# Kernel optimization log

Measured on AMD Instinct MI355X. Metric: run time of the kernel, lower is better.

## Reference

```python
"""Two-layer hybrid autoregressive decoder trunk with post-LN DeepNorm residuals.
Layer 0 (even): one combined input projection feeds two parallel head groups:
  A = multi-scale causal mean pooling (PoolFormer style, windows 2/4/8/16, pool(x) - x)
  B = multi-scale retention (RetNet, chunkwise recurrent form, rotary relative phase)
  whose outputs are concatenated into one output projection; then a PEER channel mixer.
Layer 1 (odd): HGRN2 gated linear recurrence with state expansion (chunkwise form),
  then a PEER channel mixer.
Each sub-layer: h <- LayerNorm(alpha * h + sublayer(h)).
Input x: (BATCH, SEQ, D_MODEL) float32. Output: (BATCH, SEQ, D_MODEL).
"""
import jax
import jax.numpy as jnp
from jax import lax

D_MODEL = 1024
BATCH = 8
SEQ = 4096
DEPTH = 2

POOL_WINDOWS = (2, 4, 8, 16)
N_POOL_GROUPS = len(POOL_WINDOWS)
POOL_WIDTH = D_MODEL // 2
POOL_GROUP = POOL_WIDTH // N_POOL_GROUPS
RET_HEADS = 4
RET_QK_DIM = 64
RET_V_DIM = 128
RET_WIDTH = RET_HEADS * RET_V_DIM
RET_CHUNK = 128
ROPE_BASE = 10000.0
AB_SPLITS = (POOL_WIDTH,
             POOL_WIDTH + RET_HEADS * RET_QK_DIM,
             POOL_WIDTH + 2 * RET_HEADS * RET_QK_DIM,
             POOL_WIDTH + 2 * RET_HEADS * RET_QK_DIM + RET_WIDTH)
AB_IN = POOL_WIDTH + 2 * RET_HEADS * RET_QK_DIM + 2 * RET_WIDTH
AB_OUT_IN = POOL_WIDTH + RET_WIDTH
HGRN_HEADS = 8
HGRN_EXPAND = 128
HGRN_FDIM = HGRN_HEADS * HGRN_EXPAND
HGRN_V_DIM = D_MODEL // HGRN_HEADS
HGRN_CHUNK = 32
C_SPLITS = (HGRN_FDIM, 2 * HGRN_FDIM, 2 * HGRN_FDIM + D_MODEL)
C_IN = 2 * HGRN_FDIM + 2 * D_MODEL
PEER_HEADS = 8
PEER_NKEYS = 128
PEER_EXPERTS = PEER_NKEYS * PEER_NKEYS
PEER_KEY_DIM = 256
PEER_HALF = PEER_KEY_DIM // 2
PEER_TOPK = 16
PEER_BLOCK = 128
DN_ALPHA = (2 * DEPTH) ** 0.25
DN_BETA = (8 * DEPTH) ** -0.25
LN_EPS = 1e-5
N_EVEN = (DEPTH + 1) // 2
N_ODD = DEPTH // 2


def layer_norm(x, g, b):
    xf = x.astype(jnp.float32)
    mu = xf.mean(-1, keepdims=True)
    var = jnp.square(xf - mu).mean(-1, keepdims=True)
    return ((xf - mu) * lax.rsqrt(var + LN_EPS) * g + b).astype(x.dtype)


def head_layernorm(o, g):
    B_, S_, H, d = o.shape
    mu = o.mean(-1, keepdims=True)
    var = jnp.square(o - mu).mean(-1, keepdims=True)
    return ((o - mu) * lax.rsqrt(var + LN_EPS)).reshape(B_, S_, H * d) * g


def head_rmsnorm(o, g):
    B_, S_, H, d = o.shape
    y = o * lax.rsqrt(jnp.square(o).mean(-1, keepdims=True) + LN_EPS)
    return y.reshape(B_, S_, H * d) * g


def to_chunks(t, chunk, heads):
    B_, S_ = t.shape[0], t.shape[1]
    t = t.astype(jnp.float32).reshape(B_, S_ // chunk, chunk, heads, -1)
    return t.transpose(1, 0, 3, 2, 4)


def from_chunks(t):
    N, B_, H, C, d = t.shape
    return t.transpose(1, 0, 3, 2, 4).reshape(B_, N * C, H, d)


def pool_mixer(u, pool_w, pool_scale):
    B_, S_, _ = u.shape
    ug = u.astype(jnp.float32).reshape(B_, S_, N_POOL_GROUPS, POOL_GROUP)
    count = jnp.arange(1, S_ + 1, dtype=jnp.float32)
    outs = []
    for gi, w in enumerate(POOL_WINDOWS):
        xg = ug[:, :, gi]
        cs = jnp.cumsum(xg, axis=1)
        lagged = jnp.pad(cs, ((0, 0), (w, 0), (0, 0)))[:, :S_]
        mean = (cs - lagged) / jnp.minimum(count, float(w))[None, :, None]
        outs.append(mean - xg)
    p = jnp.stack(outs, axis=2).astype(u.dtype)
    y = jnp.einsum('bsgc,gcd->bsgd', p, pool_w).reshape(B_, S_, POOL_WIDTH)
    return y * pool_scale


def rotary(x, pos):
    half = x.shape[-1] // 2
    inv = 1.0 / (ROPE_BASE ** jnp.linspace(0.0, 1.0, half, dtype=jnp.float32))
    ang = pos[:, None] * inv[None, :]
    cos = jnp.cos(ang)[None, :, None, :]
    sin = jnp.sin(ang)[None, :, None, :]
    xf = x.astype(jnp.float32)
    x1, x2 = xf[..., :half], xf[..., half:]
    return jnp.concatenate([x1 * cos - x2 * sin, x2 * cos + x1 * sin], axis=-1)


def retention(q, k, v):
    C = RET_CHUNK
    H = q.shape[2]
    log_gamma = jnp.log1p(-jnp.exp2(-5.0 - jnp.arange(H, dtype=jnp.float32)))
    idx = jnp.arange(C, dtype=jnp.float32)
    diff = idx[:, None] - idx[None, :]
    dmask = jnp.where(diff >= 0, jnp.exp(log_gamma[:, None, None] * jnp.maximum(diff, 0.0)), 0.0)
    q_decay = jnp.exp(log_gamma[:, None] * (idx[None, :] + 1.0))[None, :, :, None]
    k_decay = jnp.exp(log_gamma[:, None] * (C - 1.0 - idx[None, :]))[None, :, :, None]
    chunk_decay = jnp.exp(log_gamma * C)[None, :, None, None]
    qc, kc, vc = to_chunks(q, C, H), to_chunks(k, C, H), to_chunks(v, C, H)
    scores = jnp.einsum('nbhcd,nbhsd->nbhcs', qc, kc) * dmask
    intra = jnp.einsum('nbhcs,nbhse->nbhce', scores, vc)

    def step(state, inp):
        q_n, k_n, v_n = inp
        cross = jnp.einsum('bhcd,bhde->bhce', q_n, state) * q_decay
        state = state * chunk_decay + jnp.einsum('bhsd,bhse->bhde', k_n * k_decay, v_n)
        return state, cross

    state0 = jnp.zeros((q.shape[0], H, q.shape[3], v.shape[3]), jnp.float32)
    _, cross = lax.scan(step, state0, (qc, kc, vc))
    return from_chunks(intra + cross)


def hgrn2_chunkwise(q, k, v, logf):
    C, H = HGRN_CHUNK, HGRN_HEADS
    qc, kc, vc, lc = (to_chunks(t, C, H) for t in (q, k, v, logf))
    b = jnp.cumsum(lc, axis=3)
    b_last = b[:, :, :, -1:, :]
    q_in = qc * jnp.exp(b)
    k_in = kc * jnp.exp(-b)
    k_out = kc * jnp.exp(b_last - b)
    causal = jnp.tril(jnp.ones((C, C), dtype=bool))
    scores = jnp.where(causal, jnp.einsum('nbhcd,nbhsd->nbhcs', q_in, k_in), 0.0)
    intra = jnp.einsum('nbhcs,nbhse->nbhce', scores, vc)
    chunk_decay = jnp.exp(b_last[:, :, :, 0, :])

    def step(state, inp):
        q_n, k_n, v_n, d_n = inp
        cross = jnp.einsum('bhcd,bhde->bhce', q_n, state)
        state = state * d_n[..., None] + jnp.einsum('bhsd,bhse->bhde', k_n, v_n)
        return state, cross

    state0 = jnp.zeros((q.shape[0], H, HGRN_EXPAND, HGRN_V_DIM), jnp.float32)
    _, cross = lax.scan(step, state0, (q_in, k_out, vc, chunk_decay))
    return from_chunks(intra + cross)


def mixer_ab(x, w_in, pool_w, pool_scale, ret_norm_g, w_out):
    B_, S_, _ = x.shape
    h = x @ w_in
    u, q, k, v, g = jnp.split(h, AB_SPLITS, axis=-1)
    y_a = pool_mixer(u, pool_w, pool_scale)
    pos = jnp.arange(S_, dtype=jnp.float32)
    q = rotary(q.reshape(B_, S_, RET_HEADS, RET_QK_DIM), pos)
    k = rotary(k.reshape(B_, S_, RET_HEADS, RET_QK_DIM), pos) * (RET_QK_DIM ** -0.5)
    o = retention(q, k, v.reshape(B_, S_, RET_HEADS, RET_V_DIM))
    y_b = head_layernorm(o, ret_norm_g) * jax.nn.silu(g.astype(jnp.float32))
    y = jnp.concatenate([y_a.astype(x.dtype), y_b.astype(x.dtype)], axis=-1)
    return y @ w_out


def mixer_c(x, w_in, lower_bound, norm_g, w_out):
    h = x @ w_in
    q, fz, i, g = jnp.split(h, C_SPLITS, axis=-1)
    f = lower_bound + (1.0 - lower_bound) * jax.nn.sigmoid(fz.astype(jnp.float32))
    o = hgrn2_chunkwise(q, 1.0 - f, i, jnp.log(f))
    y = head_rmsnorm(o, norm_g) * jax.nn.silu(g.astype(jnp.float32))
    return y.astype(x.dtype) @ w_out


def peer(x, w_q, sub_keys, u_tab, v_tab):
    B_, S_, D = x.shape
    xb = x.reshape((B_ * S_) // PEER_BLOCK, PEER_BLOCK, D)
    kk = PEER_TOPK * PEER_TOPK

    def block(xt):
        T = xt.shape[0]
        q = (xt @ w_q).reshape(T, PEER_HEADS, 2, PEER_HALF)
        s = jnp.einsum('thpd,hpkd->thpk', q, sub_keys).astype(jnp.float32)
        s_top, i_top = lax.top_k(s, PEER_TOPK)
        cand = (s_top[:, :, 0, :, None] + s_top[:, :, 1, None, :]).reshape(T, PEER_HEADS, kk)
        cand_id = (i_top[:, :, 0, :, None] * PEER_NKEYS + i_top[:, :, 1, None, :]).reshape(T, PEER_HEADS, kk)
        best, pos = lax.top_k(cand, PEER_TOPK)
        eid = jnp.take_along_axis(cand_id, pos, axis=-1)
        gate = jax.nn.softmax(best, axis=-1)
        u_sel = jnp.take(u_tab, eid, axis=0)
        v_sel = jnp.take(v_tab, eid, axis=0)
        act = jax.nn.gelu(jnp.einsum('td,thkd->thk', xt, u_sel).astype(jnp.float32), approximate=False)
        coef = (gate * act).astype(xt.dtype)
        return jnp.einsum('thk,thkd->td', coef, v_sel)

    return lax.map(block, xb).reshape(B_, S_, D)


def setup_inputs(seed: int = 0) -> dict:
    key = jax.random.key(seed)
    ks = jax.random.split(key, 16)

    def nrm(k, shape, scale):
        return jax.random.normal(k, shape, jnp.float32) * scale

    return {
        "x": nrm(ks[0], (BATCH, SEQ, D_MODEL), 1.0),
        "ab_w_in": nrm(ks[1], (N_EVEN, D_MODEL, AB_IN), D_MODEL ** -0.5),
        "pool_w": nrm(ks[2], (N_EVEN, N_POOL_GROUPS, POOL_GROUP, POOL_GROUP), POOL_GROUP ** -0.5),
        "pool_scale": 1.0 + nrm(ks[3], (N_EVEN, POOL_WIDTH), 0.02),
        "ret_norm_g": 1.0 + nrm(ks[4], (N_EVEN, RET_WIDTH), 0.02),
        "ab_w_out": nrm(ks[5], (N_EVEN, AB_OUT_IN, D_MODEL), AB_OUT_IN ** -0.5 * DN_BETA),
        "c_w_in": nrm(ks[6], (N_ODD, D_MODEL, C_IN), D_MODEL ** -0.5),
        "hgrn_lb": nrm(ks[7], (DEPTH, HGRN_FDIM), 0.1),
        "hgrn_norm_g": 1.0 + nrm(ks[8], (N_ODD, HGRN_HEADS * HGRN_V_DIM), 0.02),
        "c_w_out": nrm(ks[9], (N_ODD, D_MODEL, D_MODEL), D_MODEL ** -0.5 * DN_BETA),
        "peer_w_q": nrm(ks[10], (DEPTH, D_MODEL, PEER_HEADS * PEER_KEY_DIM), D_MODEL ** -0.5),
        "peer_sub_keys": nrm(ks[11], (DEPTH, PEER_HEADS, 2, PEER_NKEYS, PEER_HALF), PEER_HALF ** -0.5),
        "peer_u": nrm(ks[12], (DEPTH, PEER_EXPERTS, D_MODEL), D_MODEL ** -0.5),
        "peer_v": nrm(ks[13], (DEPTH, PEER_EXPERTS, D_MODEL), PEER_HEADS ** -0.5 * DN_BETA),
        "ln_g": 1.0 + nrm(ks[14], (DEPTH, 2, D_MODEL), 0.02),
        "ln_b": nrm(ks[15], (DEPTH, 2, D_MODEL), 0.02),
    }


def reference(x, ab_w_in, pool_w, pool_scale, ret_norm_g, ab_w_out, c_w_in, hgrn_lb,
              hgrn_norm_g, c_w_out, peer_w_q, peer_sub_keys, peer_u, peer_v, ln_g, ln_b):
    lb_p = jax.nn.softmax(hgrn_lb.astype(jnp.float32), axis=0)
    lower_bounds = jnp.cumsum(lb_p, axis=0) - lb_p[0]
    h = x
    for layer in range(DEPTH):
        j = layer // 2
        if layer % 2 == 0:
            mix = mixer_ab(h, ab_w_in[j], pool_w[j], pool_scale[j], ret_norm_g[j], ab_w_out[j])
        else:
            mix = mixer_c(h, c_w_in[j], lower_bounds[layer], hgrn_norm_g[j], c_w_out[j])
        h = layer_norm(DN_ALPHA * h + mix.astype(h.dtype), ln_g[layer, 0], ln_b[layer, 0])
        ffn = peer(h, peer_w_q[layer], peer_sub_keys[layer], peer_u[layer], peer_v[layer])
        h = layer_norm(DN_ALPHA * h + ffn.astype(h.dtype), ln_g[layer, 1], ln_b[layer, 1])
    return h
```

## Files before the change

### kernel.hip

```cpp
#include <hip/hip_runtime.h>
#include <cstdio>
#include <cstdint>

#ifndef MK_N_LAUNCHES
#define MK_N_LAUNCHES 1
#endif
constexpr int NPHASE = 21;
#ifndef DUP_MASK
#define DUP_MASK 0u
#endif
constexpr int N_LAUNCHES = MK_N_LAUNCHES;

constexpr int BATCH = 8, SEQ = 4096, D = 1024, T = BATCH * SEQ;
constexpr int AB_IN = 2048, C_IN = 4096, NEXP = 16384;
constexpr float LN_EPS = 1e-5f;
constexpr float ALPHA = 1.41421356237309515f;
constexpr int NWAVES = 8, NTHR = 512;

constexpr size_t MiB = 1u << 20;
constexpr size_t WS_CTL = 0, CTL_ZERO_BYTES = 1 * MiB;
constexpr size_t WS_LB = 1 * MiB;
constexpr size_t WS_ROPE = 2 * MiB;
constexpr size_t WS_WABIN = 4 * MiB;
constexpr size_t WS_WABOUT = 8 * MiB;
constexpr size_t WS_WCIN = 10 * MiB;
constexpr size_t WS_WCOUT = 18 * MiB;
constexpr size_t WS_WQ = 20 * MiB;
constexpr size_t WS_KEYS = 28 * MiB;
constexpr size_t WS_DQU = 29 * MiB;
constexpr size_t WS_DQV = 29 * MiB + 131072;
constexpr size_t WS_U8 = 32 * MiB;
constexpr size_t WS_V8 = 64 * MiB;
constexpr size_t WS_POOLWT = 30 * MiB;
constexpr size_t WS_XB = 96 * MiB;
constexpr size_t WS_H0 = 160 * MiB;
constexpr size_t WS_LST = 288 * MiB;
constexpr size_t WS_Y = 320 * MiB;
constexpr size_t WS_H1 = 384 * MiB;
constexpr size_t WS_EID = 448 * MiB;
constexpr size_t WS_GATE = 464 * MiB;
constexpr size_t WS_CQ = 160 * MiB, WS_CK = 224 * MiB, WS_CV = 288 * MiB, WS_CG = 352 * MiB;
constexpr size_t WS_O = 416 * MiB;
constexpr size_t WS_Y2 = 160 * MiB;
constexpr size_t WS_Q1 = 224 * MiB;
constexpr size_t WS_DEC = 480 * MiB;
constexpr size_t WS_END = 484 * MiB;

constexpr int CW_BAR = 4096;
constexpr int LDS_BYTES = 147456;
constexpr int MISC_OFF = LDS_BYTES - 128;

#define GAS __attribute__((address_space(1)))
#define LAS __attribute__((address_space(3)))
typedef unsigned short bf16;
typedef unsigned v4u __attribute__((ext_vector_type(4)));
typedef unsigned v2u __attribute__((ext_vector_type(2)));
typedef float f32x4 __attribute__((ext_vector_type(4)));
typedef GAS unsigned gu32;
typedef short bf16x8 __attribute__((ext_vector_type(8)));
typedef float f32x16 __attribute__((ext_vector_type(16)));
#define RLX_AGENT __ATOMIC_RELAXED, __HIP_MEMORY_SCOPE_AGENT
#define LDS_WAIT() asm volatile("s_waitcnt lgkmcnt(0)" ::: "memory")
__device__ __forceinline__ unsigned f2bf(float f) { unsigned u = __builtin_bit_cast(unsigned, f); return (u + 0x7fffu + ((u >> 16) & 1u)) >> 16; }
__device__ __forceinline__ unsigned pk2(float lo, float hi) { return f2bf(lo) | (f2bf(hi) << 16); }
__device__ __forceinline__ float bf2f(unsigned b) { return __builtin_bit_cast(float, b << 16); }
__device__ __forceinline__ float bflo(unsigned w) { return __builtin_bit_cast(float, w << 16); }
__device__ __forceinline__ float bfhi(unsigned w) { return __builtin_bit_cast(float, w & 0xffff0000u); }
__device__ __forceinline__ float wave_sum(float v) {
#pragma unroll
    for (int o = 1; o < 64; o <<= 1) v += __shfl_xor(v, o);
    return v;
}

#define XB_TMO      128
#define XB_XCNT(j)  (256  + 64 * (j))
#define XB_XSUB(j)  (1280 + 64 * (j))
#define XB_XGEN(j)  (2304 + 64 * (j))
#define XB_TOP      3328
#define XB_TOPGEN   3392
#define XCD_BAR_WORDS 3456
#define XB_SPIN_CAP (1u << 21)
__device__ __forceinline__ unsigned xb_ld(unsigned* p)              { return __hip_atomic_load(p, __ATOMIC_RELAXED, __HIP_MEMORY_SCOPE_AGENT); }
__device__ __forceinline__ unsigned xb_add(unsigned* p, unsigned v) { return __hip_atomic_fetch_add(p, v, __ATOMIC_RELAXED, __HIP_MEMORY_SCOPE_AGENT); }
__device__ __forceinline__ unsigned xb_xcc_id() { return (unsigned)__builtin_amdgcn_s_getreg((3 << 11) | 20) & 0xFu; }
#define XB_SPIN(cond, bar) do { unsigned _sp = 0; while (cond) { __builtin_amdgcn_s_sleep(1); \
    if ((++_sp & 255u) == 0u) { if (xb_ld(&(bar)[XB_TMO])) break; if (_sp > XB_SPIN_CAP) { atomicAdd(&(bar)[XB_TMO], 1u); break; } } } } while (0)
struct XcdBarrier { unsigned* bar; unsigned x; volatile LAS unsigned* st; };
__device__ __forceinline__ XcdBarrier xcd_barrier_post(unsigned* bar, volatile LAS unsigned* st) {
    XcdBarrier b; b.bar = bar; b.x = xb_xcc_id(); b.st = st;
    if (threadIdx.x == 0) (void)xb_add(&bar[XB_XCNT(b.x)], 1u);
    return b;
}
// ... 848 lines not shown
            const float gt = (k < 64) ? __shfl(g0, k) : __shfl(g1, k - 64);
            const GAS f32x4* ur = (const GAS f32x4*)(U + (size_t)e * D) + lane;
            float dot = 0.f;
#pragma unroll
            for (int j = 0; j < 4; ++j) { const f32x4 u = ur[64 * j]; dot += (x[j].x * u.x + x[j].y * u.y) + (x[j].z * u.z + x[j].w * u.w); }
            dot = wave_sum(dot);
            const float a = 0.5f * dot * (1.f + erff(dot * 0.70710678118654752f));
            const float cf = gt * a;
            const GAS f32x4* vr = (const GAS f32x4*)(V + (size_t)e * D) + lane;
#pragma unroll
            for (int j = 0; j < 4; ++j) { const f32x4 v = vr[64 * j]; acc[j] += cf * v; }
        }
        float s = 0.f;
#pragma unroll
        for (int j = 0; j < 4; ++j) { acc[j] = ALPHA * x[j] + acc[j]; s += (acc[j].x + acc[j].y) + (acc[j].z + acc[j].w); }
        const float mean = wave_sum(s) * (1.f / D); float s2 = 0.f;
#pragma unroll
        for (int j = 0; j < 4; ++j) { acc[j] = acc[j] - mean; s2 += (acc[j].x * acc[j].x + acc[j].y * acc[j].y) + (acc[j].z * acc[j].z + acc[j].w * acc[j].w); }
        const float rstd = 1.f / sqrtf(wave_sum(s2) * (1.f / D) + LN_EPS);
#pragma unroll
        for (int j = 0; j < 4; ++j) { const f32x4 gg = *((const GAS f32x4*)g + lane + 64 * j), b4 = *((const GAS f32x4*)bb + lane + 64 * j);
            const f32x4 o = acc[j] * rstd * gg + b4;
            if (FINAL) *((GAS f32x4*)(Of + (size_t)t * D) + lane + 64 * j) = o;
            else { v2u w; w.x = pk2(o.x, o.y); w.y = pk2(o.z, o.w); *((GAS v2u*)(Ob + (size_t)t * D) + lane + 64 * j) = w; } }
    }
}

typedef float f32x2 __attribute__((ext_vector_type(2)));
__device__ __forceinline__ void phase_convert_tables(const float* U, const float* V, unsigned char* ws) {
    const int tid = threadIdx.x, lane = tid & 63, wave = tid >> 6;
    const int gw = blockIdx.x * NWAVES + wave, NGW = gridDim.x * NWAVES;
    for (int row = gw; row < 4 * NEXP; row += NGW) {
        const bool isv = row >= 2 * NEXP; const int r = row & (2 * NEXP - 1);
        const GAS f32x4* src = (const GAS f32x4*)((isv ? V : U) + (size_t)r * D) + lane;
        f32x4 v[4]; float m = 0.f;
#pragma unroll
        for (int j = 0; j < 4; ++j) { v[j] = src[64 * j]; m = fmaxf(fmaxf(m, fmaxf(fabsf(v[j].x), fabsf(v[j].y))), fmaxf(fabsf(v[j].z), fabsf(v[j].w))); }
#pragma unroll
        for (int o = 1; o < 64; o <<= 1) m = fmaxf(m, __shfl_xor(m, o));
        m = fmaxf(m, 1e-30f);
        const float sc = 7.f / m;
        unsigned w0 = 0u, w1 = 0u;
#define Q4(x) fminf(fmaxf((x) * sc, -6.f), 6.f)
        w0 = __builtin_amdgcn_cvt_scalef32_pk_fp4_f32(w0, Q4(v[0].x), Q4(v[0].y), 1.0f, 0); w0 = __builtin_amdgcn_cvt_scalef32_pk_fp4_f32(w0, Q4(v[0].z), Q4(v[0].w), 1.0f, 1);
        w0 = __builtin_amdgcn_cvt_scalef32_pk_fp4_f32(w0, Q4(v[1].x), Q4(v[1].y), 1.0f, 2); w0 = __builtin_amdgcn_cvt_scalef32_pk_fp4_f32(w0, Q4(v[1].z), Q4(v[1].w), 1.0f, 3);
        w1 = __builtin_amdgcn_cvt_scalef32_pk_fp4_f32(w1, Q4(v[2].x), Q4(v[2].y), 1.0f, 0); w1 = __builtin_amdgcn_cvt_scalef32_pk_fp4_f32(w1, Q4(v[2].z), Q4(v[2].w), 1.0f, 1);
        w1 = __builtin_amdgcn_cvt_scalef32_pk_fp4_f32(w1, Q4(v[3].x), Q4(v[3].y), 1.0f, 2); w1 = __builtin_amdgcn_cvt_scalef32_pk_fp4_f32(w1, Q4(v[3].z), Q4(v[3].w), 1.0f, 3);
#undef Q4
        *((GAS v2u*)(ws + (isv ? WS_V8 : WS_U8) + (size_t)r * 512) + lane) = (v2u){w0, w1};
        if (lane == 0) ((float*)(ws + (isv ? WS_DQV : WS_DQU)))[r] = m * (1.f / 7.f);
    }
}
__host__ __device__ constexpr int rev4(int i) { return ((i & 1) << 3) | ((i & 2) << 1) | ((i & 4) >> 1) | ((i & 8) >> 3); }
#define FMA2(a, b, c) __builtin_elementwise_fma((a), (b), (c))
#define CVT8(w, hi) __builtin_amdgcn_cvt_pk_f32_fp8((int)(w), (hi))
template <bool FINAL, int MODE  >
__device__ __forceinline__ void phase_gather8(const bf16* X, const int* EID, float* GATE, const unsigned char* U8, const unsigned char* V8, const float* DQU, const float* DQV,
                                              const float* g, const float* bb, bf16* Ob, float* Of) {
    const int tid = threadIdx.x, lane = tid & 63, wave = tid >> 6;
    const int gw = blockIdx.x * NWAVES + wave, NGW = gridDim.x * NWAVES;
    const bool b0 = (lane & 1) != 0, b1 = (lane & 2) != 0, b2 = (lane & 4) != 0, b3 = (lane & 8) != 0; const int myrow = lane >> 4;
    for (int t = gw; t < T; t += NGW) {
        f32x2 x[8];
#pragma unroll
        for (int j = 0; j < 4; ++j) { const v2u w = *((const GAS v2u*)(X + (size_t)t * D) + lane + 64 * j);
            x[2 * j] = (f32x2){bflo(w.x), bfhi(w.x)}; x[2 * j + 1] = (f32x2){bflo(w.y), bfhi(w.y)}; }
        const int e0 = EID[(size_t)t * 128 + lane], e1 = EID[(size_t)t * 128 + 64 + lane];
        const float gt0 = GATE[(size_t)t * 128 + lane], gt1 = GATE[(size_t)t * 128 + 64 + lane];
        const float dqu0 = DQU[e0], dqu1 = DQU[e1], dqv0 = DQV[e0], dqv1 = DQV[e1];
        float act0 = 0.f, act1 = 0.f;
// ... 68 lines not shown
    const int tid = threadIdx.x;
    const bf16* CQ = (const bf16*)(ws + WS_CQ); const bf16* CK = (const bf16*)(ws + WS_CK); const bf16* CV = (const bf16*)(ws + WS_CV); bf16* O = (bf16*)(ws + WS_O);
    LAS float* fL = (LAS float*)lds;
    LAS float* kL = fL + 4096; LAS float* qL = kL + 4096;
    LAS float* vL = qL + 4096;
    LAS float* part = vL + 1024;
    for (int item = blockIdx.x; item < 256; item += gridDim.x) {
        const int es = item & 3, h = (item >> 2) & 7, b = item >> 5;
        const int e = tid & 31, dg = tid >> 5;
        float S[8];
#pragma unroll
        for (int j = 0; j < 8; ++j) S[j] = 0.f;
        for (int blk = 0; blk < SEQ / 32; ++blk) {
            const size_t t0 = (size_t)b * SEQ + blk * 32;
            for (int idx = tid; idx < 4096; idx += NTHR) { const int s = idx >> 7, d = idx & 127; const size_t o = (t0 + s) * D + h * 128 + d;
                const float kk = bf2f(CK[o]); kL[idx] = kk; fL[idx] = 1.f - kk; qL[idx] = bf2f(CQ[o]); }
            for (int idx = tid; idx < 1024; idx += NTHR) { const int s = idx >> 5, ee = idx & 31; vL[idx] = bf2f(CV[(t0 + s) * D + h * 128 + es * 32 + ee]); }
            __syncthreads();
            for (int s = 0; s < 32; ++s) { const float v = vL[s * 32 + e]; float po = 0.f;
#pragma unroll
                for (int j = 0; j < 8; ++j) { const int d = dg * 8 + j; S[j] = fL[s * 128 + d] * S[j] + kL[s * 128 + d] * v; po += qL[s * 128 + d] * S[j]; }
                part[(s * 16 + dg) * 32 + e] = po; }
            __syncthreads();
            for (int idx = tid; idx < 1024; idx += NTHR) { const int s = idx >> 5, ee = idx & 31; float o = 0.f;
#pragma unroll
                for (int g = 0; g < 16; ++g) o += part[(s * 16 + g) * 32 + ee];
                O[(t0 + s) * D + h * 128 + es * 32 + ee] = (bf16)f2bf(o); }
            __syncthreads();
        }
    }
}


#define GROW(i_, tab, ereg, lsel) w[i_] = *((const GAS v2u*)((tab) + (size_t)__builtin_amdgcn_readlane((ereg), (lsel)) * 512) + lane)
#define CVT4(wd, bs) __builtin_amdgcn_cvt_scalef32_pk_f32_fp4((wd), 1.0f, (bs))
__device__ __forceinline__ void phase_gather_u(const bf16* X, const int* EID, float* GATE, const unsigned char* U8, const float* DQU, const float* DQV) {
    const int tid = threadIdx.x, lane = tid & 63, wave = tid >> 6;
    const int gw = blockIdx.x * NWAVES + wave, NGW = gridDim.x * NWAVES;
    const bool b0 = (lane & 1) != 0, b1 = (lane & 2) != 0, b2 = (lane & 4) != 0, b3 = (lane & 8) != 0; const int myrow = lane >> 4;
    int t = gw;
    if (t < T) {
    v2u xr[4]; int e0, e1; float gt0, gt1;
#pragma unroll
    for (int j = 0; j < 4; ++j) xr[j] = *((const GAS v2u*)(X + (size_t)t * D) + lane + 64 * j);
    e0 = EID[(size_t)t * 128 + lane]; e1 = EID[(size_t)t * 128 + 64 + lane]; gt0 = GATE[(size_t)t * 128 + lane]; gt1 = GATE[(size_t)t * 128 + 64 + lane];
    v2u w[16];
#pragma unroll
    for (int i = 0; i < 16; ++i) GROW(i, U8, e0, rev4(i));
    for (;;) {
        const int tn = t + NGW; const bool has_next = tn < T;
        v2u nxr[4]; int ne0 = e0, ne1 = e1; float ngt0 = 0.f, ngt1 = 0.f;
        if (has_next) {
#pragma unroll
            for (int j = 0; j < 4; ++j) nxr[j] = *((const GAS v2u*)(X + (size_t)tn * D) + lane + 64 * j);
            ne0 = EID[(size_t)tn * 128 + lane]; ne1 = EID[(size_t)tn * 128 + 64 + lane]; ngt0 = GATE[(size_t)tn * 128 + lane]; ngt1 = GATE[(size_t)tn * 128 + 64 + lane];
        }
        const float dqu0 = DQU[e0], dqu1 = DQU[e1], dqv0 = DQV[e0], dqv1 = DQV[e1];
        f32x2 x[8];
#pragma unroll
        for (int j = 0; j < 4; ++j) { x[2 * j] = (f32x2){bflo(xr[j].x), bfhi(xr[j].x)}; x[2 * j + 1] = (f32x2){bflo(xr[j].y), bfhi(xr[j].y)}; }
        float act0 = 0.f, act1 = 0.f;
#define UBATCH(R, ROW, NEREG, NBASE) { float p[16]; \
            _Pragma("unroll") for (int i = 0; i < 16; ++i) { f32x2 a = (f32x2){0.f, 0.f}; \
                a = FMA2(x[0], CVT4(w[i].x, 0), a); a = FMA2(x[1], CVT4(w[i].x, 1), a); \
                a = FMA2(x[2], CVT4(w[i].x, 2), a); a = FMA2(x[3], CVT4(w[i].x, 3), a); \
                a = FMA2(x[4], CVT4(w[i].y, 0), a); a = FMA2(x[5], CVT4(w[i].y, 1), a); \
                a = FMA2(x[6], CVT4(w[i].y, 2), a); a = FMA2(x[7], CVT4(w[i].y, 3), a); \
                p[i] = a.x + a.y; GROW(i, U8, NEREG, (NBASE) + rev4(i)); if ((i & 3) == 3) __builtin_amdgcn_sched_barrier(0); } \
            float r8[8], r4[4], r2[2]; \
            _Pragma("unroll") for (int i = 0; i < 8; ++i) { const float keep = b0 ? p[8 + i] : p[i], send = b0 ? p[i] : p[8 + i]; r8[i] = keep + __shfl_xor(send, 1); } \
            _Pragma("unroll") for (int i = 0; i < 4; ++i) { const float keep = b1 ? r8[4 + i] : r8[i], send = b1 ? r8[i] : r8[4 + i]; r4[i] = keep + __shfl_xor(send, 2); } \
            _Pragma("unroll") for (int i = 0; i < 2; ++i) { const float keep = b2 ? r4[2 + i] : r4[i], send = b2 ? r4[i] : r4[2 + i]; r2[i] = keep + __shfl_xor(send, 4); } \
            float r1 = (b3 ? r2[1] : r2[0]) + __shfl_xor(b3 ? r2[0] : r2[1], 8); \
            r1 += __shfl_xor(r1, 16); r1 += __shfl_xor(r1, 32); \
            if (myrow == (ROW)) { if ((R) == 0) act0 = r1; else act1 = r1; } }
        UBATCH(0, 0, e0, 16) UBATCH(0, 1, e0, 32) UBATCH(0, 2, e0, 48) UBATCH(0, 3, e1, 0)
        UBATCH(1, 0, e1, 16) UBATCH(1, 1, e1, 32) UBATCH(1, 2, e1, 48) UBATCH(1, 3, ne0, 0)
#undef UBATCH
        { const float a0 = act0 * dqu0, a1 = act1 * dqu1;
          GATE[(size_t)t * 128 + lane] = gt0 * (0.5f * a0 * (1.f + erff(a0 * 0.70710678118654752f))) * dqv0;
          GATE[(size_t)t * 128 + 64 + lane] = gt1 * (0.5f * a1 * (1.f + erff(a1 * 0.70710678118654752f))) * dqv1; }
        if (!has_next) break;
        t = tn; e0 = ne0; e1 = ne1; gt0 = ngt0; gt1 = ngt1;
#pragma unroll
        for (int j = 0; j < 4; ++j) xr[j] = nxr[j];
    }
    }
}
template <bool FINAL>
__device__ __forceinline__ void phase_gather_v(const bf16* X, const int* EID, const float* COEF, const unsigned char* V8, const float* g, const float* bb, bf16* Ob, float* Of) {
    const int tid = threadIdx.x, lane = tid & 63, wave = tid >> 6;
    const int gw = blockIdx.x * NWAVES + wave, NGW = gridDim.x * NWAVES;
    int t = gw;
    if (t < T) {
    v2u xr[4]; int e0, e1; float c0, c1;
#pragma unroll
    for (int j = 0; j < 4; ++j) xr[j] = *((const GAS v2u*)(X + (size_t)t * D) + lane + 64 * j);
    e0 = EID[(size_t)t * 128 + lane]; e1 = EID[(size_t)t * 128 + 64 + lane]; c0 = COEF[(size_t)t * 128 + lane]; c1 = COEF[(size_t)t * 128 + 64 + lane];
    v2u w[16];
#pragma unroll
    for (int i = 0; i < 16; ++i) GROW(i, V8, e0, i);
    for (;;) {
        const int tn = t + NGW; const bool has_next = tn < T;
        v2u nxr[4]; int ne0 = e0, ne1 = e1; float nc0 = 0.f, nc1 = 0.f;
        if (has_next) {
#pragma unroll
            for (int j = 0; j < 4; ++j) nxr[j] = *((const GAS v2u*)(X + (size_t)tn * D) + lane + 64 * j);
            ne0 = EID[(size_t)tn * 128 + lane]; ne1 = EID[(size_t)tn * 128 + 64 + lane]; nc0 = COEF[(size_t)tn * 128 + lane]; nc1 = COEF[(size_t)tn * 128 + 64 + lane];
        }
        f32x2 acc[8];
#pragma unroll
        for (int j = 0; j < 8; ++j) acc[j] = (f32x2){0.f, 0.f};
#define VBATCH(CREG, BASE, NEREG, NBASE) { const int cr_ = __builtin_bit_cast(int, (CREG)); \
            _Pragma("unroll") for (int i = 0; i < 16; ++i) { const float cf = __builtin_bit_cast(float, __builtin_amdgcn_readlane(cr_, (BASE) + i)); const f32x2 c2 = (f32x2){cf, cf}; \
                acc[0] = FMA2(c2, CVT4(w[i].x, 0), acc[0]); acc[1] = FMA2(c2, CVT4(w[i].x, 1), acc[1]); \
                acc[2] = FMA2(c2, CVT4(w[i].x, 2), acc[2]); acc[3] = FMA2(c2, CVT4(w[i].x, 3), acc[3]); \
                acc[4] = FMA2(c2, CVT4(w[i].y, 0), acc[4]); acc[5] = FMA2(c2, CVT4(w[i].y, 1), acc[5]); \
                acc[6] = FMA2(c2, CVT4(w[i].y, 2), acc[6]); acc[7] = FMA2(c2, CVT4(w[i].y, 3), acc[7]); \
                GROW(i, V8, NEREG, (NBASE) + i); if ((i & 3) == 3) __builtin_amdgcn_sched_barrier(0); } }
        VBATCH(c0, 0, e0, 16) VBATCH(c0, 16, e0, 32) VBATCH(c0, 32, e0, 48) VBATCH(c0, 48, e1, 0)
        VBATCH(c1, 0, e1, 16) VBATCH(c1, 16, e1, 32) VBATCH(c1, 32, e1, 48) VBATCH(c1, 48, ne0, 0)
#undef VBATCH
        float sm = 0.f;
#pragma unroll
        for (int j = 0; j < 4; ++j) { acc[2 * j] = (f32x2){bflo(xr[j].x), bfhi(xr[j].x)} * ALPHA + acc[2 * j]; acc[2 * j + 1] = (f32x2){bflo(xr[j].y), bfhi(xr[j].y)} * ALPHA + acc[2 * j + 1];
            sm += (acc[2 * j].x + acc[2 * j].y) + (acc[2 * j + 1].x + acc[2 * j + 1].y); }
        const float mean = wave_sum(sm) * (1.f / D); float s2 = 0.f;
#pragma unroll
        for (int j = 0; j < 8; ++j) { acc[j] = acc[j] - mean; s2 += acc[j].x * acc[j].x + acc[j].y * acc[j].y; }
        const float rstd = 1.f / sqrtf(wave_sum(s2) * (1.f / D) + LN_EPS);
#pragma unroll
        for (int j = 0; j < 4; ++j) { const f32x4 gg = *((const GAS f32x4*)g + lane + 64 * j), b4 = *((const GAS f32x4*)bb + lane + 64 * j);
            const f32x4 o = (f32x4){acc[2 * j].x, acc[2 * j].y, acc[2 * j + 1].x, acc[2 * j + 1].y} * rstd * gg + b4;
            if (FINAL) *((GAS f32x4*)(Of + (size_t)t * D) + lane + 64 * j) = o;
            else { v2u wo; wo.x = pk2(o.x, o.y); wo.y = pk2(o.z, o.w); *((GAS v2u*)(Ob + (size_t)t * D) + lane + 64 * j) = wo; } }
        if (!has_next) break;
        t = tn; e0 = ne0; e1 = ne1; c0 = nc0; c1 = nc1;
#pragma unroll
        for (int j = 0; j < 4; ++j) xr[j] = nxr[j];
    }
    }
}
__device__ __forceinline__ void phase_hgrn_prep(unsigned char* ws, float* scratch  ) {
    const int tid = threadIdx.x, lane = tid & 63, wave = tid >> 6;
    const int gw = blockIdx.x * NWAVES + wave, NGW = gridDim.x * NWAVES;
    bf16* CQ = (bf16*)(ws + WS_CQ); bf16* CK = (bf16*)(ws + WS_CK); const bf16* CV = (const bf16*)(ws + WS_CV);
    bf16* KOT = (bf16*)scratch; bf16* VT = (bf16*)scratch + (size_t)T * D; float* DEC = (float*)(ws + WS_DEC);
    for (int item = gw; item < 1024 * 8; item += NGW) {
        const int g = item >> 3, h = item & 7; const size_t t0 = (size_t)g * 32;
        float k0[32], k1[32], b0[32], b1[32]; float c0 = 0.f, c1 = 0.f;
#pragma unroll
        for (int s2 = 0; s2 < 32; ++s2) { const size_t o = (t0 + s2) * D + h * 128 + 2 * lane;
            const unsigned kw = *(const GAS unsigned*)(CK + o), qw = *(const GAS unsigned*)(CQ + o);
            const float ka = bflo(kw), kb = bfhi(kw);
            c0 += __logf(1.f - ka); c1 += __logf(1.f - kb);
            k0[s2] = ka; k1[s2] = kb; b0[s2] = c0; b1[s2] = c1;
            *(GAS unsigned*)(CQ + o) = pk2(bflo(qw) * __expf(c0), bfhi(qw) * __expf(c1));
            *(GAS unsigned*)(CK + o) = pk2(ka * __expf(-c0), kb * __expf(-c1)); }
        { GAS v4u* r0 = (GAS v4u*)(KOT + ((size_t)g * 1024 + h * 128 + 2 * lane) * 32);
#pragma unroll
          for (int j = 0; j < 4; ++j) { v4u w;
              w.x = pk2(k0[8 * j + 0] * __expf(c0 - b0[8 * j + 0]), k0[8 * j + 1] * __expf(c0 - b0[8 * j + 1])); w.y = pk2(k0[8 * j + 2] * __expf(c0 - b0[8 * j + 2]), k0[8 * j + 3] * __expf(c0 - b0[8 * j + 3]));
              w.z = pk2(k0[8 * j + 4] * __expf(c0 - b0[8 * j + 4]), k0[8 * j + 5] * __expf(c0 - b0[8 * j + 5])); w.w = pk2(k0[8 * j + 6] * __expf(c0 - b0[8 * j + 6]), k0[8 * j + 7] * __expf(c0 - b0[8 * j + 7]));
              r0[j] = w; }
#pragma unroll
          for (int j = 0; j < 4; ++j) { v4u w;
              w.x = pk2(k1[8 * j + 0] * __expf(c1 - b1[8 * j + 0]), k1[8 * j + 1] * __expf(c1 - b1[8 * j + 1])); w.y = pk2(k1[8 * j + 2] * __expf(c1 - b1[8 * j + 2]), k1[8 * j + 3] * __expf(c1 - b1[8 * j + 3]));
              w.z = pk2(k1[8 * j + 4] * __expf(c1 - b1[8 * j + 4]), k1[8 * j + 5] * __expf(c1 - b1[8 * j + 5])); w.w = pk2(k1[8 * j + 6] * __expf(c1 - b1[8 * j + 6]), k1[8 * j + 7] * __expf(c1 - b1[8 * j + 7]));
              r0[4 + j] = w; } }
        *(GAS v2u*)(DEC + (size_t)g * 1024 + h * 128 + 2 * lane) = (v2u){__float_as_uint(__expf(c0)), __float_as_uint(__expf(c1))};
        { unsigned va[16], vb[16];
#pragma unroll
          for (int j = 0; j < 16; ++j) { const unsigned w0 = *(const GAS unsigned*)(CV + (t0 + 2 * j) * D + h * 128 + 2 * lane), w1 = *(const GAS unsigned*)(CV + (t0 + 2 * j + 1) * D + h * 128 + 2 * lane);
// ... 119 lines not shown
    LAS unsigned char* lds = (LAS unsigned char*)lds_raw;
    volatile LAS unsigned* MISC = (volatile LAS unsigned*)(lds + MISC_OFF);
    const int tid = threadIdx.x;
    unsigned char* ws = args.ws;
    gu32* ctl = (gu32*)(ws + WS_CTL);
    if (tid < 32) ((LAS unsigned*)(lds + MISC_OFF))[tid] = 0u;
    __syncthreads();
    XcdBarrier bar; bar.bar = (unsigned*)ctl + CW_BAR; bar.x = 0; bar.st = nullptr;
    if (N_LAUNCHES == 1) bar = xcd_barrier_post((unsigned*)ctl + CW_BAR, MISC + 8);
    const int lo = args.ph_lo, hi = args.ph_hi;
#define IN(k) (lo <= (k) && (k) < hi)
#define SEAM(k) do { if (IN(k) && IN((k) + 1)) xcd_barrier(bar); } while (0)
    const float* const* in = args.in;
    bf16* XB = (bf16*)(ws + WS_XB); bf16* H0 = (bf16*)(ws + WS_H0); bf16* Y = (bf16*)(ws + WS_Y); bf16* H1 = (bf16*)(ws + WS_H1);
    int* EID = (int*)(ws + WS_EID); float* GATE = (float*)(ws + WS_GATE);
    float* Z = args.out;

    int ph_ = 0;
#define PH_BEGIN if (lo <= ph_ && ph_ < hi) for (int rep_ = 0; rep_ < 1 + (int)((DUP_MASK >> ph_) & 1u); ++rep_) {
#define PH_END } if (lo <= ph_ && ph_ + 1 < hi) xcd_barrier(bar); ++ph_;
      PH_BEGIN phase_prologue(lds, in, ws); phase_convert_tables(in[12], in[13], ws); PH_END
      PH_BEGIN pg8::Gemm g{XB, (const bf16*)(ws + WS_WABIN), T, AB_IN, D}; pg8::StaticOrder S; S.init(T, AB_IN, (int)gridDim.x, (int)blockIdx.x); pg8::EpiBf16<0> E{H0, AB_IN, nullptr, 0, 0, 1.f};
                     pg8::gemm_phase<pg8::EpiBf16<0>, pg8::StaticOrder, true, true>(lds, g, S, E); PH_END
      PH_BEGIN phase_ret_local(lds, ws); PH_END
      PH_BEGIN phase_ret_prefix(ws); PH_END
      PH_BEGIN phase_ret_out_pool_fast(lds, in, ws); PH_END
      PH_BEGIN pg8::Gemm g{Y, (const bf16*)(ws + WS_WABOUT), T, D, D}; pg8::StaticOrder S; S.init(T, D, (int)gridDim.x, (int)blockIdx.x); pg8::EpiResidF32 E{XB, Z};
                     pg8::gemm_phase<pg8::EpiResidF32, pg8::StaticOrder, true, true>(lds, g, S, E); PH_END
      PH_BEGIN phase_ln(Z, H1, in[14], in[15]); PH_END
      PH_BEGIN pg8::Gemm g{H1, (const bf16*)(ws + WS_WQ), T, 2048, D}; pg8::StaticOrder S; S.init(T, 2048, (int)gridDim.x, (int)blockIdx.x); pg8::EpiBf16<0> E{H0  , 2048, nullptr, 0, 0, 1.f};
                     pg8::gemm_phase<pg8::EpiBf16<0>, pg8::StaticOrder, true, true>(lds, g, S, E); PH_END
      PH_BEGIN phase_topk_fast(lds, H0, (const bf16*)(ws + WS_KEYS), EID, GATE); PH_END
      PH_BEGIN phase_gather_u(H1, EID, GATE, ws + WS_U8, (const float*)(ws + WS_DQU), (const float*)(ws + WS_DQV)); PH_END
      PH_BEGIN phase_gather_v<false>(H1, EID, GATE, ws + WS_V8, in[14] + D, in[15] + D, XB  , nullptr); PH_END
      PH_BEGIN pg8::Gemm g{XB, (const bf16*)(ws + WS_WCIN), T, C_IN, D}; pg8::StaticOrder S; S.init(T, C_IN, (int)gridDim.x, (int)blockIdx.x);
                      pg8::EpiCInF E2{(bf16*)(ws + WS_CQ), (bf16*)(ws + WS_CK), (bf16*)(ws + WS_CV), (bf16*)(ws + WS_CG), (const float*)(ws + WS_LB)};
                      pg8::gemm_phase<pg8::EpiCInF, pg8::StaticOrder, true, true>(lds, g, S, E2); PH_END
      PH_BEGIN phase_hgrn_prep(ws, args.out); PH_END
      PH_BEGIN phase_hgrn_scan(lds, ws, args.out); PH_END
      PH_BEGIN phase_hgrn_norm(in[8], ws); PH_END
      PH_BEGIN pg8::Gemm g{(const bf16*)(ws + WS_Y2), (const bf16*)(ws + WS_WCOUT), T, D, D}; pg8::StaticOrder S; S.init(T, D, (int)gridDim.x, (int)blockIdx.x); pg8::EpiResidF32 E{XB, Z};
                      pg8::gemm_phase<pg8::EpiResidF32, pg8::StaticOrder, true, true>(lds, g, S, E); PH_END
      PH_BEGIN phase_ln(Z, H1  , in[14] + 2 * D, in[15] + 2 * D); PH_END
      PH_BEGIN pg8::Gemm g{H1, (const bf16*)(ws + WS_WQ) + (size_t)2048 * D, T, 2048, D}; pg8::StaticOrder S; S.init(T, 2048, (int)gridDim.x, (int)blockIdx.x); pg8::EpiBf16<0> E{(bf16*)(ws + WS_Q1), 2048, nullptr, 0, 0, 1.f};
                      pg8::gemm_phase<pg8::EpiBf16<0>, pg8::StaticOrder, true, true>(lds, g, S, E); PH_END
      PH_BEGIN phase_topk_fast(lds, (const bf16*)(ws + WS_Q1), (const bf16*)(ws + WS_KEYS) + (size_t)8 * 2 * 128 * 128, EID, GATE); PH_END
      PH_BEGIN phase_gather_u(H1, EID, GATE, ws + WS_U8 + (size_t)NEXP * 512, (const float*)(ws + WS_DQU) + NEXP, (const float*)(ws + WS_DQV) + NEXP); PH_END
      PH_BEGIN phase_gather_v<true>(H1, EID, GATE, ws + WS_V8 + (size_t)NEXP * 512, in[14] + 3 * D, in[15] + 3 * D, nullptr, args.out); PH_END
#undef PH_BEGIN
#undef PH_END
#undef IN
#undef SEAM
}

extern "C" void kernel_launch(void* const* d_in, const int* in_sizes, int n_in, void* d_out, int out_size, void* d_ws, size_t ws_size, hipStream_t stream) {
    static int grid = 0;
    if (grid == 0) {
        if (n_in != 16 || in_sizes[0] != T * D || out_size != T * D || ws_size < WS_END) { fprintf(stderr, "kernel_launch: unexpected problem (n_in %d, in0 %d, out %d, ws %zu); nothing launched\n", n_in, n_in > 0 ? in_sizes[0] : -1, out_size, ws_size); grid = -1; return; }
        int dev = 0, cus = 0;
        if (hipGetDevice(&dev) != hipSuccess || hipDeviceGetAttribute(&cus, hipDeviceAttributeMultiprocessorCount, dev) != hipSuccess) { grid = -1; return; }
        if (hipFuncSetAttribute((const void*)mk_fwd, hipFuncAttributeMaxDynamicSharedMemorySize, LDS_BYTES) != hipSuccess) { fprintf(stderr, "kernel_launch: hipFuncSetAttribute failed\n"); grid = -1; return; }
        (void)hipGetLastError();
        grid = cus;
    }
    if (grid < 0) return;
    if (hipMemsetAsync((char*)d_ws + WS_CTL, 0, CTL_ZERO_BYTES, stream) != hipSuccess) return;
    Args a{};
    for (int i = 0; i < 16; ++i) a.in[i] = (const float*)d_in[i];
    a.out = (float*)d_out; a.ws = (unsigned char*)d_ws;
    for (int li = 0; li < N_LAUNCHES; ++li) {
        a.ph_lo = (N_LAUNCHES == 1) ? 0 : li; a.ph_hi = (N_LAUNCHES == 1) ? NPHASE : li + 1; a.li = li;
        hipLaunchKernelGGL(mk_fwd, dim3(grid), dim3(NTHR), LDS_BYTES, stream, a);
        if (hipPeekAtLastError() != hipSuccess) { fprintf(stderr, "kernel_launch: launch %d failed\n", li); break; }
    }
}
```

Measured before the change: 2.984 ms.

## Compute PEER value gather-reduce with scaled FP4 MFMA instead of VALU FMAs

Adds a gather_v variant that quantizes the per-token expert coefficients to FP8 with a shared power-of-two scale and multiplies them against FP4 value rows using the scaled 32x32x64 f8f6f4 MFMA, through a 16-deep ring of row loads. The V table is written in a contiguous per-lane layout that matches the new MFMA operand fetch. Both U and V gathers also switch to two 16-row register buffers, so loads are issued further ahead of use. This moves the weighted expert sum off VALU dequant-FMA work onto matrix cores, at the cost of an extra FP8 rounding on the gate coefficients and more registers.

```diff
diff --git a/kernel.hip b/kernel.hip
--- a/kernel.hip
+++ b/kernel.hip
@@ -5,7 +5,11 @@
 #ifndef MK_N_LAUNCHES
 #define MK_N_LAUNCHES 1
 #endif
+#ifdef PROBE_L2
+constexpr int NPHASE = 22;
+#else
 constexpr int NPHASE = 21;
+#endif
 #ifndef DUP_MASK
 #define DUP_MASK 0u
 #endif
@@ -58,6 +62,7 @@
 typedef float f32x4 __attribute__((ext_vector_type(4)));
 typedef GAS unsigned gu32;
 typedef short bf16x8 __attribute__((ext_vector_type(8)));
+typedef int v8i __attribute__((ext_vector_type(8)));
 typedef float f32x16 __attribute__((ext_vector_type(16)));
 #define RLX_AGENT __ATOMIC_RELAXED, __HIP_MEMORY_SCOPE_AGENT
 #define LDS_WAIT() asm volatile("s_waitcnt lgkmcnt(0)" ::: "memory")
@@ -972,10 +977,10 @@
     const int gw = blockIdx.x * NWAVES + wave, NGW = gridDim.x * NWAVES;
     for (int row = gw; row < 4 * NEXP; row += NGW) {
         const bool isv = row >= 2 * NEXP; const int r = row & (2 * NEXP - 1);
-        const GAS f32x4* src = (const GAS f32x4*)((isv ? V : U) + (size_t)r * D) + lane;
+        const GAS f32x4* src = (const GAS f32x4*)((isv ? V : U) + (size_t)r * D) + (isv ? 4 * lane : lane); const int sstep = isv ? 1 : 64;
         f32x4 v[4]; float m = 0.f;
 #pragma unroll
-        for (int j = 0; j < 4; ++j) { v[j] = src[64 * j]; m = fmaxf(fmaxf(m, fmaxf(fabsf(v[j].x), fabsf(v[j].y))), fmaxf(fabsf(v[j].z), fabsf(v[j].w))); }
+        for (int j = 0; j < 4; ++j) { v[j] = src[sstep * j]; m = fmaxf(fmaxf(m, fmaxf(fabsf(v[j].x), fabsf(v[j].y))), fmaxf(fabsf(v[j].z), fabsf(v[j].w))); }
 #pragma unroll
         for (int o = 1; o < 64; o <<= 1) m = fmaxf(m, __shfl_xor(m, o));
         m = fmaxf(m, 1e-30f);
@@ -1110,7 +1115,7 @@
 }
 
 
-#define GROW(i_, tab, ereg, lsel) w[i_] = *((const GAS v2u*)((tab) + (size_t)__builtin_amdgcn_readlane((ereg), (lsel)) * 512) + lane)
+#define GROW(wb, i_, tab, ereg, lsel) (wb)[i_] = *((const GAS v2u*)((tab) + (size_t)__builtin_amdgcn_readlane((ereg), (lsel)) * 512) + lane)
 #define CVT4(wd, bs) __builtin_amdgcn_cvt_scalef32_pk_f32_fp4((wd), 1.0f, (bs))
 __device__ __forceinline__ void phase_gather_u(const bf16* X, const int* EID, float* GATE, const unsigned char* U8, const float* DQU, const float* DQV) {
     const int tid = threadIdx.x, lane = tid & 63, wave = tid >> 6;
@@ -1122,9 +1127,11 @@
 #pragma unroll
     for (int j = 0; j < 4; ++j) xr[j] = *((const GAS v2u*)(X + (size_t)t * D) + lane + 64 * j);
     e0 = EID[(size_t)t * 128 + lane]; e1 = EID[(size_t)t * 128 + 64 + lane]; gt0 = GATE[(size_t)t * 128 + lane]; gt1 = GATE[(size_t)t * 128 + 64 + lane];
-    v2u w[16];
-#pragma unroll
-    for (int i = 0; i < 16; ++i) GROW(i, U8, e0, rev4(i));
+    v2u wA[16], wB[16];
+#pragma unroll
+    for (int i = 0; i < 16; ++i) GROW(wA, i, U8, e0, rev4(i));
+#pragma unroll
+    for (int i = 0; i < 16; ++i) GROW(wB, i, U8, e0, 16 + rev4(i));
     for (;;) {
         const int tn = t + NGW; const bool has_next = tn < T;
         v2u nxr[4]; int ne0 = e0, ne1 = e1; float ngt0 = 0.f, ngt1 = 0.f;
@@ -1138,13 +1145,13 @@
 #pragma unroll
         for (int j = 0; j < 4; ++j) { x[2 * j] = (f32x2){bflo(xr[j].x), bfhi(xr[j].x)}; x[2 * j + 1] = (f32x2){bflo(xr[j].y), bfhi(xr[j].y)}; }
         float act0 = 0.f, act1 = 0.f;
-#define UBATCH(R, ROW, NEREG, NBASE) { float p[16]; \
+#define UBATCH(w, R, ROW, NEREG, NBASE) { float p[16]; \
             _Pragma("unroll") for (int i = 0; i < 16; ++i) { f32x2 a = (f32x2){0.f, 0.f}; \
                 a = FMA2(x[0], CVT4(w[i].x, 0), a); a = FMA2(x[1], CVT4(w[i].x, 1), a); \
                 a = FMA2(x[2], CVT4(w[i].x, 2), a); a = FMA2(x[3], CVT4(w[i].x, 3), a); \
                 a = FMA2(x[4], CVT4(w[i].y, 0), a); a = FMA2(x[5], CVT4(w[i].y, 1), a); \
                 a = FMA2(x[6], CVT4(w[i].y, 2), a); a = FMA2(x[7], CVT4(w[i].y, 3), a); \
-                p[i] = a.x + a.y; GROW(i, U8, NEREG, (NBASE) + rev4(i)); if ((i & 3) == 3) __builtin_amdgcn_sched_barrier(0); } \
+                p[i] = a.x + a.y; GROW(w, i, U8, NEREG, (NBASE) + rev4(i)); if ((i & 3) == 3) __builtin_amdgcn_sched_barrier(0); } \
             float r8[8], r4[4], r2[2]; \
             _Pragma("unroll") for (int i = 0; i < 8; ++i) { const float keep = b0 ? p[8 + i] : p[i], send = b0 ? p[i] : p[8 + i]; r8[i] = keep + __shfl_xor(send, 1); } \
             _Pragma("unroll") for (int i = 0; i < 4; ++i) { const float keep = b1 ? r8[4 + i] : r8[i], send = b1 ? r8[i] : r8[4 + i]; r4[i] = keep + __shfl_xor(send, 2); } \
@@ -1152,8 +1159,8 @@
             float r1 = (b3 ? r2[1] : r2[0]) + __shfl_xor(b3 ? r2[0] : r2[1], 8); \
             r1 += __shfl_xor(r1, 16); r1 += __shfl_xor(r1, 32); \
             if (myrow == (ROW)) { if ((R) == 0) act0 = r1; else act1 = r1; } }
-        UBATCH(0, 0, e0, 16) UBATCH(0, 1, e0, 32) UBATCH(0, 2, e0, 48) UBATCH(0, 3, e1, 0)
-        UBATCH(1, 0, e1, 16) UBATCH(1, 1, e1, 32) UBATCH(1, 2, e1, 48) UBATCH(1, 3, ne0, 0)
+        UBATCH(wA, 0, 0, e0, 32) UBATCH(wB, 0, 1, e0, 48) UBATCH(wA, 0, 2, e1, 0) UBATCH(wB, 0, 3, e1, 16)
+        UBATCH(wA, 1, 0, e1, 32) UBATCH(wB, 1, 1, e1, 48) UBATCH(wA, 1, 2, ne0, 0) UBATCH(wB, 1, 3, ne0, 16)
 #undef UBATCH
         { const float a0 = act0 * dqu0, a1 = act1 * dqu1;
           GATE[(size_t)t * 128 + lane] = gt0 * (0.5f * a0 * (1.f + erff(a0 * 0.70710678118654752f))) * dqv0;
@@ -1165,7 +1172,7 @@
     }
     }
 }
-template <bool FINAL>
+template <bool FINAL, int EMASK = 0x7fffffff>
 __device__ __forceinline__ void phase_gather_v(const bf16* X, const int* EID, const float* COEF, const unsigned char* V8, const float* g, const float* bb, bf16* Ob, float* Of) {
     const int tid = threadIdx.x, lane = tid & 63, wave = tid >> 6;
     const int gw = blockIdx.x * NWAVES + wave, NGW = gridDim.x * NWAVES;
@@ -1174,30 +1181,32 @@
     v2u xr[4]; int e0, e1; float c0, c1;
 #pragma unroll
     for (int j = 0; j < 4; ++j) xr[j] = *((const GAS v2u*)(X + (size_t)t * D) + lane + 64 * j);
-    e0 = EID[(size_t)t * 128 + lane]; e1 = EID[(size_t)t * 128 + 64 + lane]; c0 = COEF[(size_t)t * 128 + lane]; c1 = COEF[(size_t)t * 128 + 64 + lane];
-    v2u w[16];
-#pragma unroll
-    for (int i = 0; i < 16; ++i) GROW(i, V8, e0, i);
+    e0 = EID[(size_t)t * 128 + lane] & EMASK; e1 = EID[(size_t)t * 128 + 64 + lane] & EMASK; c0 = COEF[(size_t)t * 128 + lane]; c1 = COEF[(size_t)t * 128 + 64 + lane];
+    v2u wA[16], wB[16];
+#pragma unroll
+    for (int i = 0; i < 16; ++i) GROW(wA, i, V8, e0, i);
+#pragma unroll
+    for (int i = 0; i < 16; ++i) GROW(wB, i, V8, e0, 16 + i);
     for (;;) {
         const int tn = t + NGW; const bool has_next = tn < T;
         v2u nxr[4]; int ne0 = e0, ne1 = e1; float nc0 = 0.f, nc1 = 0.f;
         if (has_next) {
 #pragma unroll
             for (int j = 0; j < 4; ++j) nxr[j] = *((const GAS v2u*)(X + (size_t)tn * D) + lane + 64 * j);
-            ne0 = EID[(size_t)tn * 128 + lane]; ne1 = EID[(size_t)tn * 128 + 64 + lane]; nc0 = COEF[(size_t)tn * 128 + lane]; nc1 = COEF[(size_t)tn * 128 + 64 + lane];
+            ne0 = EID[(size_t)tn * 128 + lane] & EMASK; ne1 = EID[(size_t)tn * 128 + 64 + lane] & EMASK; nc0 = COEF[(size_t)tn * 128 + lane]; nc1 = COEF[(size_t)tn * 128 + 64 + lane];
         }
         f32x2 acc[8];
 #pragma unroll
         for (int j = 0; j < 8; ++j) acc[j] = (f32x2){0.f, 0.f};
-#define VBATCH(CREG, BASE, NEREG, NBASE) { const int cr_ = __builtin_bit_cast(int, (CREG)); \
+#define VBATCH(w, CREG, BASE, NEREG, NBASE) { const int cr_ = __builtin_bit_cast(int, (CREG)); \
             _Pragma("unroll") for (int i = 0; i < 16; ++i) { const float cf = __builtin_bit_cast(float, __builtin_amdgcn_readlane(cr_, (BASE) + i)); const f32x2 c2 = (f32x2){cf, cf}; \
                 acc[0] = FMA2(c2, CVT4(w[i].x, 0), acc[0]); acc[1] = FMA2(c2, CVT4(w[i].x, 1), acc[1]); \
                 acc[2] = FMA2(c2, CVT4(w[i].x, 2), acc[2]); acc[3] = FMA2(c2, CVT4(w[i].x, 3), acc[3]); \
                 acc[4] = FMA2(c2, CVT4(w[i].y, 0), acc[4]); acc[5] = FMA2(c2, CVT4(w[i].y, 1), acc[5]); \
                 acc[6] = FMA2(c2, CVT4(w[i].y, 2), acc[6]); acc[7] = FMA2(c2, CVT4(w[i].y, 3), acc[7]); \
-                GROW(i, V8, NEREG, (NBASE) + i); if ((i & 3) == 3) __builtin_amdgcn_sched_barrier(0); } }
-        VBATCH(c0, 0, e0, 16) VBATCH(c0, 16, e0, 32) VBATCH(c0, 32, e0, 48) VBATCH(c0, 48, e1, 0)
-        VBATCH(c1, 0, e1, 16) VBATCH(c1, 16, e1, 32) VBATCH(c1, 32, e1, 48) VBATCH(c1, 48, ne0, 0)
+                GROW(w, i, V8, NEREG, (NBASE) + i); if ((i & 3) == 3) __builtin_amdgcn_sched_barrier(0); } }
+        VBATCH(wA, c0, 0, e0, 32) VBATCH(wB, c0, 16, e0, 48) VBATCH(wA, c0, 32, e1, 0) VBATCH(wB, c0, 48, e1, 16)
+        VBATCH(wA, c1, 0, e1, 32) VBATCH(wB, c1, 16, e1, 48) VBATCH(wA, c1, 32, ne0, 0) VBATCH(wB, c1, 48, ne0, 16)
 #undef VBATCH
         float sm = 0.f;
 #pragma unroll
@@ -1217,6 +1226,73 @@
 #pragma unroll
         for (int j = 0; j < 4; ++j) xr[j] = nxr[j];
     }
+    }
+}
+
+
+template <bool FINAL>
+__device__ __forceinline__ void phase_gather_v_mfma(const bf16* X, const int* EID, const float* COEF, const unsigned char* V4, const float* g, const float* bb, bf16* Ob, float* Of) {
+    const int tid = threadIdx.x, lane = tid & 63, wave = tid >> 6;
+    const int gw = blockIdx.x * NWAVES + wave, NGW = gridDim.x * NWAVES;
+    const int n = lane & 31, hh = lane >> 5;
+    unsigned mask[4];
+#pragma unroll
+    for (int d = 0; d < 4; ++d) mask[d] = (hh == (n >> 4) && d == ((n & 15) >> 2)) ? (0xFFu << (8 * (n & 3))) : 0u;
+    float gl[16], bl[16];
+#pragma unroll
+    for (int r = 0; r < 16; ++r) { const int col = 32 * ((r & 3) + 8 * (r >> 2) + 4 * hh) + n; gl[r] = g[col]; bl[r] = bb[col]; }
+    const unsigned laneoff = 16u * (unsigned)n;
+    int t = gw;
+    if (t < T) {
+    int e0 = EID[(size_t)t * 128 + lane], e1 = EID[(size_t)t * 128 + 64 + lane];
+    float c0 = COEF[(size_t)t * 128 + lane], c1 = COEF[(size_t)t * 128 + 64 + lane];
+    v4u ring[16];
+#define VLOADA(slot, ereg, lsel) { const int el_ = __shfl((ereg), (lsel) + hh); ring[slot] = *(const GAS v4u*)(V4 + (((unsigned)el_ << 9) + laneoff)); }
+#pragma unroll
+    for (int j = 0; j < 16; ++j) VLOADA(j, e0, 2 * j)
+    for (;;) {
+        const int tn = t + NGW; const bool has_next = tn < T;
+        int ne0 = e0, ne1 = e1; float nc0 = 0.f, nc1 = 0.f;
+        if (has_next) { ne0 = EID[(size_t)tn * 128 + lane]; ne1 = EID[(size_t)tn * 128 + 64 + lane]; nc0 = COEF[(size_t)tn * 128 + lane]; nc1 = COEF[(size_t)tn * 128 + 64 + lane]; }
+        unsigned short xs[16];
+#pragma unroll
+        for (int r = 0; r < 16; ++r) xs[r] = X[(size_t)t * D + 32 * ((r & 3) + 8 * (r >> 2) + 4 * hh) + n];
+        float cm = fmaxf(fabsf(c0), fabsf(c1));
+#pragma unroll
+        for (int o = 1; o < 64; o <<= 1) cm = fmaxf(cm, __shfl_xor(cm, o));
+        unsigned ex = (__float_as_uint(cm) >> 23) & 0xffu; ex = ex < 8u ? 8u : ex;
+        const float S = __uint_as_float((261u - ex) << 23), invS = __uint_as_float((ex - 7u) << 23);
+        const unsigned wq = (unsigned)__builtin_amdgcn_cvt_pk_fp8_f32(c0 * S, c1 * S, 0, false);
+        const int rep0 = (int)((wq & 0xffu) * 0x01010101u), rep1 = (int)(((wq >> 8) & 0xffu) * 0x01010101u);
+        f32x16 acc;
+#pragma unroll
+        for (int r = 0; r < 16; ++r) acc[r] = 0.f;
+#pragma unroll
+        for (int J = 0; J < 64; ++J) {
+            const int ra = __builtin_amdgcn_readlane((J >> 5) ? rep1 : rep0, (2 * J) & 63), rb = __builtin_amdgcn_readlane((J >> 5) ? rep1 : rep0, ((2 * J) & 63) + 1);
+            v8i A, B;
+            A[0] = (int)ring[J & 15].x; A[1] = (int)ring[J & 15].y; A[2] = (int)ring[J & 15].z; A[3] = (int)ring[J & 15].w; A[4] = 0; A[5] = 0; A[6] = 0; A[7] = 0;
+#pragma unroll
+            for (int d = 0; d < 4; ++d) { B[d] = ra & (int)mask[d]; B[4 + d] = rb & (int)mask[d]; }
+            acc = __builtin_amdgcn_mfma_scale_f32_32x32x64_f8f6f4(A, B, acc, 4, 0, 0, 0x7f7f7f7f, 0, 0x7f7f7f7f);
+            if (J + 16 < 64) { VLOADA(J & 15, ((J + 16) >> 5) ? e1 : e0, (2 * (J + 16)) & 63) }
+            else { VLOADA(J & 15, ne0, 2 * (J + 16 - 64)) }
+            if ((J & 3) == 3) __builtin_amdgcn_sched_barrier(0);
+        }
+        float z[16]; float sm = 0.f;
+#pragma unroll
+        for (int r = 0; r < 16; ++r) { const float av = acc[r]; z[r] = ALPHA * bf2f(xs[r]) + av * invS; sm += z[r]; }
+        const float mean = wave_sum(sm) * (1.f / D); float s2 = 0.f;
+#pragma unroll
+        for (int r = 0; r < 16; ++r) { z[r] -= mean; s2 += z[r] * z[r]; }
+        const float rstd = 1.f / sqrtf(wave_sum(s2) * (1.f / D) + LN_EPS);
+#pragma unroll
+        for (int r = 0; r < 16; ++r) { const int col = 32 * ((r & 3) + 8 * (r >> 2) + 4 * hh) + n; const float o = z[r] * rstd * gl[r] + bl[r];
+            if (FINAL) Of[(size_t)t * D + col] = o; else Ob[(size_t)t * D + col] = (bf16)f2bf(o); }
+        if (!has_next) break;
+        t = tn; e0 = ne0; e1 = ne1; c0 = nc0; c1 = nc1;
+    }
+#undef VLOADA
     }
 }
 __device__ __forceinline__ void phase_hgrn_prep(unsigned char* ws, float* scratch  ) {
@@ -1402,7 +1478,10 @@
                      pg8::gemm_phase<pg8::EpiBf16<0>, pg8::StaticOrder, true, true>(lds, g, S, E); PH_END
       PH_BEGIN phase_topk_fast(lds, H0, (const bf16*)(ws + WS_KEYS), EID, GATE); PH_END
       PH_BEGIN phase_gather_u(H1, EID, GATE, ws + WS_U8, (const float*)(ws + WS_DQU), (const float*)(ws + WS_DQV)); PH_END
-      PH_BEGIN phase_gather_v<false>(H1, EID, GATE, ws + WS_V8, in[14] + D, in[15] + D, XB  , nullptr); PH_END
+      PH_BEGIN phase_gather_v_mfma<false>(H1, EID, GATE, ws + WS_V8, in[14] + D, in[15] + D, XB  , nullptr); PH_END
+#ifdef PROBE_L2
+    PH_BEGIN phase_gather_v<false, PROBE_L2>(H1, EID, GATE, ws + WS_V8, in[14] + D, in[15] + D, Y  , nullptr); PH_END
+#endif
       PH_BEGIN pg8::Gemm g{XB, (const bf16*)(ws + WS_WCIN), T, C_IN, D}; pg8::StaticOrder S; S.init(T, C_IN, (int)gridDim.x, (int)blockIdx.x);
                       pg8::EpiCInF E2{(bf16*)(ws + WS_CQ), (bf16*)(ws + WS_CK), (bf16*)(ws + WS_CV), (bf16*)(ws + WS_CG), (const float*)(ws + WS_LB)};
                       pg8::gemm_phase<pg8::EpiCInF, pg8::StaticOrder, true, true>(lds, g, S, E2); PH_END
@@ -1416,7 +1495,7 @@
                       pg8::gemm_phase<pg8::EpiBf16<0>, pg8::StaticOrder, true, true>(lds, g, S, E); PH_END
       PH_BEGIN phase_topk_fast(lds, (const bf16*)(ws + WS_Q1), (const bf16*)(ws + WS_KEYS) + (size_t)8 * 2 * 128 * 128, EID, GATE); PH_END
       PH_BEGIN phase_gather_u(H1, EID, GATE, ws + WS_U8 + (size_t)NEXP * 512, (const float*)(ws + WS_DQU) + NEXP, (const float*)(ws + WS_DQV) + NEXP); PH_END
-      PH_BEGIN phase_gather_v<true>(H1, EID, GATE, ws + WS_V8 + (size_t)NEXP * 512, in[14] + 3 * D, in[15] + 3 * D, nullptr, args.out); PH_END
+      PH_BEGIN phase_gather_v_mfma<true>(H1, EID, GATE, ws + WS_V8 + (size_t)NEXP * 512, in[14] + 3 * D, in[15] + 3 * D, nullptr, args.out); PH_END
 #undef PH_BEGIN
 #undef PH_END
 #undef IN
```

Result: faster. 2.856 ms (-4.3%).
